# Performance work log

Hardware: AMD Instinct MI355X
Metric: run time of the kernel (lower is better)

## Reference

```python
"""Two-layer bidirectional hybrid encoder trunk with parallel head groups.

Each layer is a pre-RMSNorm residual block modulated by a per-sequence conditioning
vector c (adaLN shift / scale / gate). One combined input projection feeds three
parallel token mixers that all read the same modulated input:
  A) LongNet-style dilated sliding-window attention with ALiBi; three (window, dilation)
     branches (128,1), (512,4), (2048,16) merged by their softmax denominators,
  B) PoolFormer-style multi-scale centred mean pooling (windows 2,4,8,16) minus identity,
     per-group linear map and per-channel scale,
  C) NATTEN-style 2-D neighbourhood attention over a (ROWS x 64) token grid with a learned
     2-D relative position bias.
Mixer outputs are concatenated over head groups and sent through one output projection,
then a conditioned SwiGLU FFN follows. A final RMSNorm closes the trunk.

Inputs: x (BATCH, SEQ, D_MODEL), c (BATCH, D_MODEL), per-layer stacked weights.
Output: (BATCH, SEQ, D_MODEL).
"""
import jax, jax.numpy as jnp
from jax import lax
import numpy as np

D_MODEL = 1024
BATCH = 8
SEQ = 4096
DEPTH = 2

HEAD_DIM = 64
N_HEADS_A = 6
N_HEADS_C = 6
WIDTH_A = N_HEADS_A * HEAD_DIM
WIDTH_C = N_HEADS_C * HEAD_DIM
WIDTH_B = D_MODEL - WIDTH_A - WIDTH_C
POOL_WINDOWS = (2, 4, 8, 16)
N_POOL_GROUPS = len(POOL_WINDOWS)
POOL_GROUP_DIM = WIDTH_B // N_POOL_GROUPS
DILATED_CONFIGS = ((128, 1), (512, 4), (2048, 16))
GRID_W = 64
NA_ROWS_MAX = 8
NA_COLS = 16
D_FF = -(-(8 * D_MODEL) // (3 * 256)) * 256
PROJ_WIDTH = 3 * WIDTH_A + WIDTH_B + 3 * WIDTH_C
EPS = 1e-6
NEG = -1e30


def rmsnorm(x, g):
    xf = x.astype(jnp.float32)
    y = xf * lax.rsqrt(jnp.mean(xf * xf, axis=-1, keepdims=True) + EPS)
    return (y * g.astype(jnp.float32)).astype(x.dtype)


def to_heads(a, n_heads):
    b, s, _ = a.shape
    return a.reshape(b, s, n_heads, HEAD_DIM).transpose(0, 2, 1, 3)


def from_heads(a):
    b, h, s, d = a.shape
    return a.transpose(0, 2, 1, 3).reshape(b, s, h * d)


def dilated_window_branch(q, k, v, slopes, window, dil):
    """Bidirectional dilated window: query t attends to t + j*dil, |j| <= window/(2*dil).
    Positions are regrouped by t mod dil so the pattern becomes a banded window of
    +-half positions inside each residue subsequence, evaluated on 3-block bands.
    Returns normalised output (B,H,S,hd) and log-sum-exp (B,H,S), both float32."""
    B, H, S, hd = q.shape
    half = window // (2 * dil)
    blk = half
    chunk = dil * blk
    L = -(-S // chunk) * chunk
    n = L // dil
    nb = n // blk

    def prep(a):
        a = jnp.pad(a, ((0, 0), (0, 0), (0, L - S), (0, 0)))
        a = a.reshape(B, H, n, dil, hd).transpose(0, 1, 3, 2, 4)
        return a.reshape(B, H, dil, nb, blk, hd)

    def band(a):
        z = jnp.zeros_like(a[:, :, :, :1])
        prev = jnp.concatenate([z, a[:, :, :, :-1]], axis=3)
        nxt = jnp.concatenate([a[:, :, :, 1:], z], axis=3)
        return jnp.concatenate([prev, a, nxt], axis=4)

    qb = prep(q)
    kn = band(prep(k))
    vn = band(prep(v))

    qi = jnp.arange(nb)[:, None] * blk + jnp.arange(blk)[None, :]
    ki = (jnp.arange(nb)[:, None] - 1) * blk + jnp.arange(3 * blk)[None, :]
    rel = ki[:, None, :] - qi[:, :, None]
    kpos = ki[None] * dil + jnp.arange(dil)[:, None, None]
    kvalid = (ki >= 0)[None] & (kpos < S)
    allowed = (jnp.abs(rel) <= half)[None] & kvalid[:, :, None, :]
    dist = (jnp.abs(rel) * dil).astype(jnp.float32)

    s = jnp.einsum('bhrnqd,bhrnkd->bhrnqk', qb, kn,
                   preferred_element_type=jnp.float32) * (hd ** -0.5)
    s = s - slopes[None, :, None, None, None, None] * dist[None, None, None]
    s = jnp.where(allowed[None, None], s, NEG)
    m = jnp.max(s, axis=-1, keepdims=True)
    p = jnp.exp(s - m)
    den = jnp.sum(p, axis=-1)
    o = jnp.einsum('bhrnqk,bhrnkd->bhrnqd', p.astype(v.dtype), vn,
                   preferred_element_type=jnp.float32) / den[..., None]
    lse = m[..., 0] + jnp.log(den)
    o = o.reshape(B, H, dil, n, hd).transpose(0, 1, 3, 2, 4).reshape(B, H, L, hd)[:, :, :S]
    lse = lse.reshape(B, H, dil, n).transpose(0, 1, 3, 2).reshape(B, H, L)[:, :, :S]
    return o, lse


def dilated_mixture_attention(q, k, v):
    """LongNet mixture of dilations: branch outputs weighted by their softmax denominators."""
    n_h = q.shape[1]
    slopes = 2.0 ** (-8.0 * (jnp.arange(n_h, dtype=jnp.float32) + 1.0) / n_h)
    outs, lses = [], []
    for window, dil in DILATED_CONFIGS:
        o, lse = dilated_window_branch(q, k, v, slopes, window, dil)
        outs.append(o)
        lses.append(lse)
    w = jax.nn.softmax(jnp.stack(lses, axis=0), axis=0)
    return jnp.sum(w[..., None] * jnp.stack(outs, axis=0), axis=0)


def neighbourhood_attention(q, k, v, rpb):
    """2-D neighbourhood attention on the (ROWS, GRID_W) grid; window min(8,ROWS) x 16,
    clamped inside the grid; key/value rows gathered per query row; rpb (H, 15, 31)."""
    B, H, S, hd = q.shape
    R = S // GRID_W
    wr = min(NA_ROWS_MAX, R)
    q = q.reshape(B, H, R, GRID_W, hd)
    k = k.reshape(B, H, R, GRID_W, hd)
    v = v.reshape(B, H, R, GRID_W, hd)
    rows = jnp.arange(R)
    rstart = jnp.clip(rows - wr // 2, 0, R - wr)
    krow = rstart[:, None] + jnp.arange(wr)[None, :]
    kg = k[:, :, krow]
    vg = v[:, :, krow]
    cols = jnp.arange(GRID_W)
    cstart = jnp.clip(cols - NA_COLS // 2, 0, GRID_W - NA_COLS)
    col_in = (cols[None, :] >= cstart[:, None]) & (cols[None, :] < cstart[:, None] + NA_COLS)
    s = jnp.einsum('bhrqd,bhrikd->bhrqik', q, kg,
                   preferred_element_type=jnp.float32) * (hd ** -0.5)
    dr = krow - rows[:, None] + (NA_ROWS_MAX - 1)
    dc = jnp.clip(cols[None, :] - cols[:, None] + NA_COLS - 1, 0, 2 * NA_COLS - 2)
    bias = rpb[:, dr[:, None, :, None], dc[None, :, None, :]]
    s = s + bias[None].astype(jnp.float32)
    s = jnp.where(col_in[:, None, :], s, NEG)
    p = jax.nn.softmax(s, axis=(-2, -1))
    o = jnp.einsum('bhrqik,bhrikd->bhrqd', p.astype(v.dtype), vg,
                   preferred_element_type=jnp.float32)
    return o.reshape(B, H, S, hd)


def multiscale_pool(u, w_pool, pool_scale):
    """Centred mean pooling (valid positions only) minus identity, per-group linear, per-channel scale.
    u: (B,S,WIDTH_B); w_pool: (G,gd,gd); pool_scale: (WIDTH_B,)."""
    B, S, _ = u.shape
    uf = u.astype(jnp.float32)
    csum = jnp.concatenate([jnp.zeros((B, 1, WIDTH_B), jnp.float32), jnp.cumsum(uf, axis=1)], axis=1)
    t = jnp.arange(S)
    outs = []
    for g, w in enumerate(POOL_WINDOWS):
        lo = jnp.clip(t - w // 2, 0, S - 1)
        hi = jnp.clip(t + w // 2 - 1, 0, S - 1)
        seg = csum[:, :, g * POOL_GROUP_DIM:(g + 1) * POOL_GROUP_DIM]
        tot = seg[:, hi + 1] - seg[:, lo]
        cnt = (hi - lo + 1).astype(jnp.float32)
        outs.append(tot / cnt[None, :, None])
    pooled = jnp.concatenate(outs, axis=-1) - uf
    pooled = pooled.reshape(B, S, N_POOL_GROUPS, POOL_GROUP_DIM)
    y = jnp.einsum('bsgc,gcd->bsgd', pooled, w_pool.astype(jnp.float32)).reshape(B, S, WIDTH_B)
    return y * pool_scale.astype(jnp.float32)


def setup_inputs(seed: int = 0) -> dict:
    key = jax.random.key(seed)
    ks = jax.random.split(key, 16)
    f32 = jnp.float32
    nrm = lambda k, shape, sc: jax.random.normal(k, shape, f32) * sc
    return {
        "x": nrm(ks[0], (BATCH, SEQ, D_MODEL), 1.0),
        "c": nrm(ks[1], (BATCH, D_MODEL), 1.0),
        "w_ada": nrm(ks[2], (DEPTH, D_MODEL, 6 * D_MODEL), D_MODEL ** -0.5),
        "b_ada": nrm(ks[3], (DEPTH, 6 * D_MODEL), 0.02),
        "norm_mix": 1.0 + nrm(ks[4], (DEPTH, D_MODEL), 0.05),
        "w_in": nrm(ks[5], (DEPTH, D_MODEL, PROJ_WIDTH), D_MODEL ** -0.5),
        "norm_a_out": 1.0 + nrm(ks[6], (DEPTH, WIDTH_A), 0.05),
        "norm_c_out": 1.0 + nrm(ks[7], (DEPTH, WIDTH_C), 0.05),
        "w_pool": nrm(ks[8], (DEPTH, N_POOL_GROUPS, POOL_GROUP_DIM, POOL_GROUP_DIM), POOL_GROUP_DIM ** -0.5),
        "pool_scale": 1.0 + nrm(ks[9], (DEPTH, WIDTH_B), 0.1),
        "rpb": nrm(ks[10], (DEPTH, N_HEADS_C, 2 * NA_ROWS_MAX - 1, 2 * NA_COLS - 1), 0.1),
        "w_out": nrm(ks[11], (DEPTH, D_MODEL, D_MODEL), D_MODEL ** -0.5),
        "norm_ffn": 1.0 + nrm(ks[12], (DEPTH, D_MODEL), 0.05),
        "w_ffn_in": nrm(ks[13], (DEPTH, D_MODEL, 2 * D_FF), D_MODEL ** -0.5),
        "w_ffn_out": nrm(ks[14], (DEPTH, D_FF, D_MODEL), D_FF ** -0.5),
        "norm_final": 1.0 + nrm(ks[15], (D_MODEL,), 0.05),
    }


def reference(x, c, w_ada, b_ada, norm_mix, w_in, norm_a_out, norm_c_out, w_pool,
              pool_scale, rpb, w_out, norm_ffn, w_ffn_in, w_ffn_out, norm_final):
    dt = x.dtype
    c_act = jax.nn.silu(c)
    splits = np.cumsum([WIDTH_A, WIDTH_A, WIDTH_A, WIDTH_B, WIDTH_C, WIDTH_C]).tolist()
    for l in range(DEPTH):
        mod = c_act @ w_ada[l] + b_ada[l]
        sh1, sc1, g1, sh2, sc2, g2 = jnp.split(mod, 6, axis=-1)

        h = rmsnorm(x, norm_mix[l]) * (1.0 + sc1[:, None]) + sh1[:, None]
        z = h @ w_in[l]
        qa, ka, va, ub, qc, kc, vc = jnp.split(z, splits, axis=-1)

        oa = dilated_mixture_attention(to_heads(qa, N_HEADS_A), to_heads(ka, N_HEADS_A),
                                       to_heads(va, N_HEADS_A))
        oa = rmsnorm(from_heads(oa), norm_a_out[l]).astype(dt)
        ob = multiscale_pool(ub, w_pool[l], pool_scale[l]).astype(dt)
        oc = neighbourhood_attention(to_heads(qc, N_HEADS_C), to_heads(kc, N_HEADS_C),
                                     to_heads(vc, N_HEADS_C), rpb[l])
        oc = rmsnorm(from_heads(oc), norm_c_out[l]).astype(dt)

        mix = jnp.concatenate([oa, ob, oc], axis=-1) @ w_out[l]
        x = x + g1[:, None] * mix

        h2 = rmsnorm(x, norm_ffn[l]) * (1.0 + sc2[:, None]) + sh2[:, None]
        gate, up = jnp.split(h2 @ w_ffn_in[l], 2, axis=-1)
        ffn = (jax.nn.silu(gate) * up) @ w_ffn_out[l]
        x = x + g2[:, None] * ffn
    return rmsnorm(x, norm_final)
```

## Files before the change

### kernel.hip

```cpp
#include <hip/hip_runtime.h>
#include <hip/hip_cooperative_groups.h>
#include <cstdio>
#include <cstdint>
namespace cg = cooperative_groups;
#ifndef MK_PER_PHASE
#define MK_PER_PHASE 0
#endif
namespace pg8 {
#define PG8_LAS __attribute__((address_space(3)))
typedef unsigned short bf16_t;
typedef short bf16x8 __attribute__((ext_vector_type(8)));
typedef float f32x4 __attribute__((ext_vector_type(4)));
typedef unsigned u32x4 __attribute__((ext_vector_type(4)));
constexpr int BM = 256, BK = 64, HALF = 128, HTB = HALF * BK * 2  , STAGE_BYTES = 8 * HTB, NXCD = 8, WGM = 8;

__host__ __device__ __forceinline__ int lds_byte(int r, int c) { const int st = (r >> 4) * 2 + (c >> 5), rr = r & 15, cc = c & 31, ob = rr * 64 + cc * 2; return st * 1024 + (ob ^ (((ob >> 9) & 1) << 5)); }
__host__ __device__ __forceinline__ void stage_rc(int b, int& R, int& C) { const int st = b / 1024, sb = b % 1024, swz = sb ^ (((sb >> 9) & 1) << 5); R = (st >> 1) * 16 + swz / 64; C = (st & 1) * 32 + (swz % 64) / 2; }
__host__ __device__ __forceinline__ int perm32(int rho) { const int n = rho >> 4, i = rho & 15; return 8 * (i >> 2) + 4 * n + (i & 3); }

struct Unit { int pm, pn; };
struct Gemm { const bf16_t* A; const bf16_t* Bt; int M, N, K; };

struct StaticOrder {
    int nM, nN, nwg, G, c;
// ... 291 lines not shown
        red[(wave * 8 + 4) * 64 + lane] = acc4; red[(wave * 8 + 5) * 64 + lane] = acc5; red[(wave * 8 + 6) * 64 + lane] = acc6; red[(wave * 8 + 7) * 64 + lane] = acc7;
        __syncthreads();
        { const int b = wave; float s = 0.f;
#pragma unroll
          for (int w = 0; w < 8; ++w) s += red[(w * 8 + b) * 64 + lane];
          mod[((size_t)l * NB + b) * 6144 + col] = s + a.b_ada[(size_t)l * 6144 + col]; }
        __syncthreads();
    }
    LAS float* scr = (LAS float*)(lds + wave * 16384);
    const int gw = blockIdx.x * NWAVES + wave, NGW = gridDim.x * NWAVES;
    constexpr int I_IN = (DM / 64) * (PW / 32), I_OUT = (DM / 64) * (DM / 32), I_FI = (DM / 64) * (2 * FF / 32), I_FO = (FF / 64) * (DM / 32), I_L = I_IN + I_OUT + I_FI + I_FO;
    for (int it = gw; it < NLAYER * I_L; it += NGW) {
        const int l = it / I_L; int r = it % I_L;
        unsigned char* wl = a.ws + WS_W + (size_t)l * W_LAYER;
        if (r < I_IN) { transpose_item<false>(a.w_in + (size_t)l * DM * PW, DM, PW, (bf16_t*)(wl + W_IN), scr, r, lane); continue; } r -= I_IN;
        if (r < I_OUT) { transpose_item<false>(a.w_out + (size_t)l * DM * DM, DM, DM, (bf16_t*)(wl + W_OUT), scr, r, lane); continue; } r -= I_OUT;
        if (r < I_FI) { transpose_item<true>(a.w_ffn_in + (size_t)l * DM * 2 * FF, DM, 2 * FF, (bf16_t*)(wl + W_FI), scr, r, lane); continue; } r -= I_FI;
        transpose_item<false>(a.w_ffn_out + (size_t)l * FF * DM, FF, DM, (bf16_t*)(wl + W_FO), scr, r, lane);
    }
}

template <bool FINAL>
__device__ __forceinline__ void norm_rows(const float* X, const float* g, const float* sc, const float* sh, bf16_t* H, float* outF, int gw, int NGW, int lane) {
    for (int m = 2 * gw; m < MTOK; m += 2 * NGW) {
        const f32x4* xr = (const f32x4*)(X + (size_t)m * DM) + lane;
        f32x4 v[2][4]; float s0 = 0.f, s1 = 0.f;
#pragma unroll
        for (int j = 0; j < 4; ++j) { v[0][j] = xr[64 * j]; v[1][j] = xr[256 + 64 * j]; }
#pragma unroll
        for (int j = 0; j < 4; ++j) { s0 += (v[0][j][0] * v[0][j][0] + v[0][j][1] * v[0][j][1]) + (v[0][j][2] * v[0][j][2] + v[0][j][3] * v[0][j][3]);
                                      s1 += (v[1][j][0] * v[1][j][0] + v[1][j][1] * v[1][j][1]) + (v[1][j][2] * v[1][j][2] + v[1][j][3] * v[1][j][3]); }
        const float rstd0 = 1.0f / sqrtf(wave_sum(s0) * (1.0f / DM) + EPS), rstd1 = 1.0f / sqrtf(wave_sum(s1) * (1.0f / DM) + EPS);
        const int b = m >> 12;
#pragma unroll
        for (int j = 0; j < 4; ++j) { const int col = 4 * lane + 256 * j; const f32x4 gv = *(const f32x4*)(g + col);
            f32x4 y0 = v[0][j] * rstd0 * gv, y1 = v[1][j] * rstd1 * gv;
            if (FINAL) { *(f32x4*)(outF + (size_t)m * DM + col) = y0; *(f32x4*)(outF + (size_t)(m + 1) * DM + col) = y1; }
            else { const f32x4 scv = *(const f32x4*)(sc + (size_t)b * 6144 + col) + 1.0f, shv = *(const f32x4*)(sh + (size_t)b * 6144 + col);
                y0 = y0 * scv + shv; y1 = y1 * scv + shv; u32x2 w0, w1; w0.x = pk2(y0[0], y0[1]); w0.y = pk2(y0[2], y0[3]); w1.x = pk2(y1[0], y1[1]); w1.y = pk2(y1[2], y1[3]);
                *(u32x2*)(H + (size_t)m * DM + col) = w0; *(u32x2*)(H + (size_t)(m + 1) * DM + col) = w1; } }
    }
}


template <bool FINAL>
__device__ __forceinline__ void norm_rows_bf(const bf16_t* X, const float* g, const float* sc, const float* sh, bf16_t* H, float* outF, int gw, int NGW, int lane) {
    constexpr int NR = 4;
    u32x4 raw[NR][2], nxt[NR][2];
    { const int m = NR * gw; if (m < MTOK) { const u32x4* xr = (const u32x4*)(X + (size_t)m * DM) + lane;
#pragma unroll
        for (int r = 0; r < NR; ++r) { raw[r][0] = xr[128 * r]; raw[r][1] = xr[128 * r + 64]; } } }
    for (int m = NR * gw; m < MTOK; m += NR * NGW) {
        { const int mn = m + NR * NGW < MTOK ? m + NR * NGW : m; const u32x4* xn = (const u32x4*)(X + (size_t)mn * DM) + lane;
#pragma unroll
          for (int r = 0; r < NR; ++r) { nxt[r][0] = xn[128 * r]; nxt[r][1] = xn[128 * r + 64]; } }
        float ss[NR];
#pragma unroll
        for (int r = 0; r < NR; ++r) { ss[r] = 0.f;
#pragma unroll
            for (int j = 0; j < 2; ++j)
#pragma unroll
                for (int e = 0; e < 4; ++e) { const unsigned w = raw[r][j][e]; const float lo = bf_lo(w), hi = bf_hi(w); ss[r] += lo * lo + hi * hi; } }
        float rstd[NR];
#pragma unroll
        for (int r = 0; r < NR; ++r) rstd[r] = 1.0f / sqrtf(wave_sum(ss[r]) * (1.0f / DM) + EPS);
        const int b = m >> 12;
#pragma unroll
        for (int j = 0; j < 2; ++j) { const int col = 8 * lane + 512 * j;
            float gg[8], aa[8], bb[8];
#pragma unroll
            for (int q = 0; q < 2; ++q) { const f32x4 gv = *(const f32x4*)(g + col + 4 * q);
                f32x4 scv = (f32x4){0.f, 0.f, 0.f, 0.f}, shv = scv;
                if (!FINAL) { scv = *(const f32x4*)(sc + (size_t)b * 6144 + col + 4 * q); shv = *(const f32x4*)(sh + (size_t)b * 6144 + col + 4 * q); }
#pragma unroll
                for (int e = 0; e < 4; ++e) { gg[4 * q + e] = gv[e]; aa[4 * q + e] = 1.0f + scv[e]; bb[4 * q + e] = shv[e]; } }
#pragma unroll
            for (int r = 0; r < NR; ++r) {
                float y[8];
#pragma unroll
                for (int e = 0; e < 4; ++e) { const unsigned w = raw[r][j][e]; y[2 * e] = bf_lo(w) * rstd[r] * gg[2 * e]; y[2 * e + 1] = bf_hi(w) * rstd[r] * gg[2 * e + 1]; }
                if (!FINAL) {
#pragma unroll
                    for (int e = 0; e < 8; ++e) y[e] = y[e] * aa[e] + bb[e]; }
                if (FINAL) { float* o = outF + (size_t)(m + r) * DM + col; *(f32x4*)o = (f32x4){y[0], y[1], y[2], y[3]}; *(f32x4*)(o + 4) = (f32x4){y[4], y[5], y[6], y[7]}; }
                else { u32x4 w; w.x = pk2(y[0], y[1]); w.y = pk2(y[2], y[3]); w.z = pk2(y[4], y[5]); w.w = pk2(y[6], y[7]); *(u32x4*)(H + (size_t)(m + r) * DM + col) = w; } } }
#pragma unroll
        for (int r = 0; r < NR; ++r) { raw[r][0] = nxt[r][0]; raw[r][1] = nxt[r][1]; }
    }
}
#define LDS_BARRIER() asm volatile("s_waitcnt lgkmcnt(0)\n\ts_barrier" ::: "memory")
__device__ __forceinline__ void pool_phase(const Args& a, int l, LAS unsigned char* lds, int tid) {
    const bf16_t* UB = (const bf16_t*)(a.ws + WS_Z) + 6 * ZSEG; bf16_t* MIX = (bf16_t*)(a.ws + WS_MIX);
    constexpr int PLP = 528, WTP = 144;
    LAS bf16_t* us = (LAS bf16_t*)lds;
    LAS unsigned char* plb = lds + 40960;
    LAS unsigned char* wt = lds + 40960 + 64 * PLP;
    static_assert(40960 + 64 * PLP + 256 * WTP <= 131072, "pool LDS map");
    const int G = gridDim.x; int unit = blockIdx.x;
    if (unit >= 512) return;
    const int c = tid & 255, g = c >> 6, th = tid >> 8, hw = 1 << g;
    const int wave = tid >> 6, lane = tid & 63, r = lane & 31, hh = lane >> 5, mg = wave & 3, mt = wave >> 2;
    { const float* wp = a.w_pool + (size_t)l * 4 * 4096;
      for (int i = tid; i < 4 * 4096; i += NTHR) { const int gg = i >> 12, cc = (i >> 6) & 63, dd = i & 63; *(LAS bf16_t*)(wt + (gg * 64 + dd) * WTP + cc * 2) = (bf16_t)f2bf(wp[i]); } }
    const float psc0 = a.pool_scale[l * 256 + mg * 64 + r], psc1 = a.pool_scale[l * 256 + mg * 64 + 32 + r];
    u32x4 pre[5];
#define POOL_LOAD(unit_) do { const int b_ = (unit_) >> 6, t0_ = ((unit_) & 63) * 64; _Pragma("unroll") for (int i_ = 0; i_ < 5; ++i_) { const int q_ = tid + NTHR * i_, rr_ = q_ >> 5, ch_ = q_ & 31, t_ = t0_ - 8 + rr_; \
        pre[i_] = (u32x4){0u, 0u, 0u, 0u}; if (t_ >= 0 && t_ < SEQ) pre[i_] = *(const u32x4*)(UB + (size_t)(b_ * SEQ + t_) * 256 + ch_ * 8); } } while (0)
    POOL_LOAD(unit);
#define US(row_) __builtin_bit_cast(float, (unsigned)us[(row_) * 256 + c] << 16)
    for (; unit < 512; unit += G) {
        const int b = unit >> 6, t0 = (unit & 63) * 64;
        LDS_BARRIER();
#pragma unroll
        for (int i = 0; i < 5; ++i) { const int q = tid + NTHR * i, rr = q >> 5, ch = q & 31; *(LAS u32x4*)(us + rr * 256 + ch * 8) = pre[i]; }
        LDS_BARRIER();
        if (unit + G < 512) POOL_LOAD(unit + G);
        { const int tt0 = th * 32; float s = 0.f;
          for (int q = tt0 + 8 - hw; q <= tt0 + 8 + hw - 1; ++q) s += US(q);
          for (int tt = tt0; tt < tt0 + 32; tt += 4) {
              float av[4], bv[4], cv[4], ic[4];
#pragma unroll
              for (int e = 0; e < 4; ++e) { av[e] = US(tt + e + 8 + hw); bv[e] = US(tt + e + 8 - hw); cv[e] = US(tt + e + 8);
                  const int t = t0 + tt + e; int lo = t - hw; if (lo < 0) lo = 0; int hi = t + hw - 1; if (hi > SEQ - 1) hi = SEQ - 1; ic[e] = __builtin_amdgcn_rcpf((float)(hi - lo + 1)); }
#pragma unroll
              for (int e = 0; e < 4; ++e) { *(LAS bf16_t*)(plb + (tt + e) * PLP + c * 2) = (bf16_t)f2bf(s * ic[e] - cv[e]); s += av[e] - bv[e]; } } }
        LDS_BARRIER();
        {
          const LAS unsigned char* ap = plb + (32 * mt + r) * PLP + (mg * 64 + 8 * hh) * 2;
          const LAS unsigned char* bp = wt + (mg * 64 + r) * WTP + (8 * hh) * 2;
          f32x16 y0, y1;
#pragma unroll
          for (int i = 0; i < 16; ++i) { y0[i] = 0.f; y1[i] = 0.f; }
#pragma unroll
          for (int s4 = 0; s4 < 4; ++s4) { const bf16x8 af = *(const LAS bf16x8*)(ap + 32 * s4), b0 = *(const LAS bf16x8*)(bp + 32 * s4), b1 = *(const LAS bf16x8*)(bp + 32 * WTP + 32 * s4);
              y0 = __builtin_amdgcn_mfma_f32_32x32x16_bf16(af, b0, y0, 0, 0, 0); y1 = __builtin_amdgcn_mfma_f32_32x32x16_bf16(af, b1, y1, 0, 0, 0); }
          bf16_t* op = MIX + (size_t)(b * SEQ + t0 + 32 * mt + 4 * hh) * DM + 384 + mg * 64 + r;
#pragma unroll
          for (int i = 0; i < 16; ++i) { const int tk = (i & 3) + 8 * (i >> 2); op[(size_t)tk * DM] = (bf16_t)f2bf(y0[i] * psc0); op[(size_t)tk * DM + 32] = (bf16_t)f2bf(y1[i] * psc1); } }
    }
#undef US
#undef POOL_LOAD
    __syncthreads();
}

constexpr int VP = 144;
constexpr int KT_OFF = 0, VT_OFF = 384 * VP, RPB_OFF = 2 * 384 * VP, QT_OFF = 121856;
static_assert(RPB_OFF + 6 * 15 * 31 * 4 <= QT_OFF && QT_OFF + 256 * VP <= LDS_XB_OFF, "attention LDS map");
struct PassDesc { int mode, b, h, ls, res, i0, r0, sub; };
#define D_KRLO(d_) rstart_of((d_).r0)
#define D_KRHI(d_) (rstart_of((d_).r0 + 3) + 7)
__device__ __forceinline__ int rstart_of(int r) { int s = r - 4; return s < 0 ? 0 : (s > 56 ? 56 : s); }
__device__ __forceinline__ s16x4 vtr(const LAS unsigned char* p) { return __builtin_bit_cast(s16x4, __builtin_amdgcn_ds_read_tr16_b64_v4i16((LAS s16x4*)p)); }
constexpr int NA_UNITS = 48 * 3 * 16, NC_UNITS = 48 * 16;

__device__ __forceinline__ void get_pass(int s, int nA, PassDesc& d) {
    const int x = blockIdx.x & 7, li = blockIdx.x >> 3, G = gridDim.x; const bool xa = (G == 256);
    d.mode = 0; d.b = 0; d.h = 0; d.ls = 0; d.res = 0; d.i0 = 0; d.r0 = 0; d.sub = 0;
    if (s < nA) { const int ia = xa ? li + 32 * s : (int)blockIdx.x + s * G, bh = (xa ? 6 * x : 0) + ia / 48, u = ia % 48, br = u >> 4, q = u & 15; d.mode = 0; d.b = bh / 6; d.h = bh % 6; d.ls = 2 * br;
        const int cpr = 16 >> d.ls;
        d.res = q / cpr; d.i0 = (q % cpr) * 256; }
    else { const int c = s - nA, ic = xa ? li + 32 * (c >> 1) : (int)blockIdx.x + (c >> 1) * G, bh = (xa ? 6 * x : 0) + ic / 16, quad = ic & 15; d.mode = 1; d.b = bh / 6; d.h = bh % 6; d.sub = c & 1; d.r0 = 4 * quad; }
}
__device__ __forceinline__ int pass_qtok(const PassDesc& d, int wave, int lane) {
    const int r = lane & 31;
    return d.mode == 0 ? (((d.i0 + 32 * wave + r) << d.ls) + d.res) : ((d.r0 + 2 * (wave >> 2) + (r >> 4)) * 64 + 16 * (wave & 3) + (r & 15));
}
__device__ __forceinline__ void attn_load_kv(const PassDesc& d, const bf16_t* Z, int tid, u32x4 (&kr)[6], u32x4 (&vr)[6]) {
    const bf16_t* Kb = Z + (size_t)(d.mode == 0 ? 1 : 4) * ZSEG + (size_t)(d.b * 6 + d.h) * SEQ * 64;
    const int n = SEQ >> d.ls;
    int tq_ = tid; asm volatile("" : "+v"(tq_));
#pragma unroll
    for (int i = 0; i < 6; ++i) { const int q = tq_ + NTHR * i, row = q >> 3, ch = q & 7; int tok;
        if (d.mode == 0) { int j = d.i0 - 64 + row; j = j < 0 ? 0 : (j > n - 1 ? n - 1 : j); tok = (j << d.ls) + d.res; }
        else { const int krhi_ = D_KRHI(d); int kr_ = D_KRLO(d) + 6 * d.sub + (row >> 6); kr_ = kr_ > krhi_ ? krhi_ : kr_; tok = kr_ * 64 + (row & 63); }
        const bf16_t* p = Kb + tok * 64 + ch * 8; kr[i] = *(const u32x4*)p; vr[i] = *(const u32x4*)(p + ZSEG); }
}
__device__ __forceinline__ void attn_load_q(const PassDesc& d, const bf16_t* Z, int wave, int lane, bf16x8 (&qf)[4]) {
    const bf16_t* qp = Z + (size_t)(d.mode == 0 ? 0 : 3) * ZSEG + ((size_t)(d.b * 6 + d.h) * SEQ + pass_qtok(d, wave, lane)) * 64 + 8 * (lane >> 5);
#pragma unroll
    for (int s = 0; s < 4; ++s) qf[s] = *(const bf16x8*)(qp + 16 * s);
}
__device__ __forceinline__ void attn_stage(LAS unsigned char* lds, int tid, const u32x4 (&kr)[6], const u32x4 (&vr)[6], const bf16x8 (&qf)[4]) {
    { const int wave_ = tid >> 6, lane_ = tid & 63; LAS unsigned char* qp_ = lds + QT_OFF + (32 * wave_ + (lane_ & 31)) * VP + 16 * (lane_ >> 5);
#pragma unroll
// ... 88 lines not shown
    for (int st = 0; st < NST; ++st) { bool act;
        if (MODE == 0) { const int jb_ = d.i0 - 64 + 32 * (wave + st); act = !(jb_ + 31 < 0 || jb_ >= L.n); }
        else { const int kr_ = D_KRLO(d) + 6 * d.sub + st; act = !(kr_ > D_KRHI(d) || kr_ < wlo || kr_ > whi); }
        if (act) { s_lo = st < s_lo ? st : s_lo; s_hi = st + 1; } }
#pragma unroll 1
    for (int st = s_lo; st < s_hi; st += 2) {
        if (st + 1 < s_hi) attn_step<MODE, 2>(d, L, lds, rpbl, m, l, o0, o1, wave, lane, st);
        else attn_step<MODE, 1>(d, L, lds, rpbl, m, l, o0, o1, wave, lane, st);
    }
}
__device__ __forceinline__ void attn_final(const Args& a, const PassDesc& d, float m, float l, const f32x16& o0, const f32x16& o1, int wave, int lane) {
    const int hh = lane >> 5, tq = pass_qtok(d, wave, lane);
    const float lt = l + __shfl_xor(l, 32), inv = 1.0f / lt;
    const int slot = d.mode == 0 ? (d.ls >> 1) : 3;
    bf16_t* op = (bf16_t*)(a.ws + WS_OBR + (size_t)slot * OBR_STRIDE) + ((size_t)d.b * SEQ + tq) * 384 + d.h * 64 + 4 * hh;
#pragma unroll
    for (int g4 = 0; g4 < 4; ++g4) {
        u32x2 w0, w1; w0.x = pk2(o0[4 * g4] * inv, o0[4 * g4 + 1] * inv); w0.y = pk2(o0[4 * g4 + 2] * inv, o0[4 * g4 + 3] * inv);
        w1.x = pk2(o1[4 * g4] * inv, o1[4 * g4 + 1] * inv); w1.y = pk2(o1[4 * g4 + 2] * inv, o1[4 * g4 + 3] * inv);
        *(u32x2*)(op + 8 * g4) = w0; *(u32x2*)(op + 32 + 8 * g4) = w1; }
    if (d.mode == 0 && hh == 0) ((float*)(a.ws + WS_LSE))[((size_t)(d.ls >> 1) * MTOK + (size_t)d.b * SEQ + tq) * 6 + d.h] = (m + __log2f(lt)) * LN2;
}

__device__ __forceinline__ void phase_mix(const Args& a, int l, LAS unsigned char* lds, int tid, int lane, int wave) {
    pool_phase(a, l, lds, tid);
    LAS float* rpbl = (LAS float*)(lds + RPB_OFF);
    for (int i = tid; i < 6 * 15 * 31; i += NTHR) rpbl[i] = a.rpb[(size_t)l * 2790 + i] * LOG2E;
    const bf16_t* Z = (const bf16_t*)(a.ws + WS_Z);
    const int G = gridDim.x, bx = blockIdx.x;
    const int nA = (G == 256) ? 9 : (bx < NA_UNITS ? (NA_UNITS - bx + G - 1) / G : 0), nC = (G == 256) ? 3 : (bx < NC_UNITS ? (NC_UNITS - bx + G - 1) / G : 0), npass = nA + 2 * nC;
    PassDesc cur, nxt; u32x4 kr[6], vr[6]; bf16x8 qc[4];
    float m = -1e30f, lsum = 0.f; f32x16 o0, o1;
#pragma unroll
    for (int i = 0; i < 16; ++i) { o0[i] = 0.f; o1[i] = 0.f; }
    get_pass(0, nA, cur); nxt = cur;
    if (npass > 0) { attn_load_kv(cur, Z, tid, kr, vr); attn_load_q(cur, Z, wave, lane, qc); }
#pragma unroll 1
    for (int s = 0; s < npass; ++s) {
        LDS_BARRIER();
        attn_stage(lds, tid, kr, vr, qc);
        LDS_BARRIER();
        if (s + 1 < npass) { get_pass(s + 1, nA, nxt); attn_load_kv(nxt, Z, tid, kr, vr); attn_load_q(nxt, Z, wave, lane, qc); }
        if (cur.mode == 0 || cur.sub == 0) { m = -1e30f; lsum = 0.f;
#pragma unroll
            for (int i = 0; i < 16; ++i) { o0[i] = 0.f; o1[i] = 0.f; } }
        if (cur.mode == 0) attn_compute<0>(cur, lds, rpbl, m, lsum, o0, o1, wave, lane);
        else attn_compute<1>(cur, lds, rpbl, m, lsum, o0, o1, wave, lane);
        if (cur.mode == 0 || cur.sub == 1) attn_final(a, cur, m, lsum, o0, o1, wave, lane);
        cur = nxt;
    }
    __syncthreads();
}

__device__ __forceinline__ void phase_combine(const Args& a, int l, int lane, int gw, int NGW) {
    const bf16_t* __restrict__ OB = (const bf16_t*)(a.ws + WS_OBR); const float* __restrict__ LSE = (const float*)(a.ws + WS_LSE); bf16_t* __restrict__ MIX = (bf16_t*)(a.ws + WS_MIX);
    constexpr size_t OS = OBR_STRIDE / 2; constexpr int NT = 4;
    const bool act = lane < 48; const int ch = act ? 8 * lane : 0, hd = ch >> 6;
    float ga[8], gc[8];
    { const f32x4 a0 = *(const f32x4*)(a.norm_a_out + l * 384 + ch), a1 = *(const f32x4*)(a.norm_a_out + l * 384 + ch + 4), c0 = *(const f32x4*)(a.norm_c_out + l * 384 + ch), c1 = *(const f32x4*)(a.norm_c_out + l * 384 + ch + 4);
#pragma unroll
      for (int e = 0; e < 4; ++e) { ga[e] = a0[e]; ga[4 + e] = a1[e]; gc[e] = c0[e]; gc[4 + e] = c1[e]; } }
    for (int tok0 = NT * gw; tok0 < MTOK; tok0 += NT * NGW) {
        u32x4 w[NT][4]; float ls[NT][3];
#pragma unroll
        for (int t = 0; t < NT; ++t) { const size_t tok = tok0 + t;
#pragma unroll
            for (int br = 0; br < 4; ++br) w[t][br] = *(const u32x4*)(OB + br * OS + tok * 384 + ch);
#pragma unroll
            for (int br = 0; br < 3; ++br) ls[t][br] = LSE[((size_t)br * MTOK + tok) * 6 + hd]; }
#pragma unroll
        for (int t = 0; t < NT; ++t) { const size_t tok = tok0 + t;
            const float l0 = ls[t][0], l1 = ls[t][1], l2 = ls[t][2];
            const float mx = fmaxf(l0, fmaxf(l1, l2)), e0 = __expf(l0 - mx), e1 = __expf(l1 - mx), e2 = __expf(l2 - mx), inv = 1.0f / (e0 + e1 + e2);
            float va[8], vc[8]; float ssa = 0.f, ssc = 0.f;
#pragma unroll
            for (int e = 0; e < 4; ++e) { const unsigned w0 = w[t][0][e], w1 = w[t][1][e], w2 = w[t][2][e], w3 = w[t][3][e];
                va[2 * e] = (e0 * bf_lo(w0) + e1 * bf_lo(w1) + e2 * bf_lo(w2)) * inv; va[2 * e + 1] = (e0 * bf_hi(w0) + e1 * bf_hi(w1) + e2 * bf_hi(w2)) * inv;
                vc[2 * e] = bf_lo(w3); vc[2 * e + 1] = bf_hi(w3);
                ssa += va[2 * e] * va[2 * e] + va[2 * e + 1] * va[2 * e + 1]; ssc += vc[2 * e] * vc[2 * e] + vc[2 * e + 1] * vc[2 * e + 1]; }
            if (!act) { ssa = 0.f; ssc = 0.f; }
            const float ra = 1.0f / sqrtf(wave_sum(ssa) * (1.0f / 384.0f) + EPS), rc = 1.0f / sqrtf(wave_sum(ssc) * (1.0f / 384.0f) + EPS);
            if (act) { u32x4 oa, oc;
#pragma unroll
                for (int e = 0; e < 4; ++e) { oa[e] = pk2(va[2 * e] * ra * ga[2 * e], va[2 * e + 1] * ra * ga[2 * e + 1]); oc[e] = pk2(vc[2 * e] * rc * gc[2 * e], vc[2 * e + 1] * rc * gc[2 * e + 1]); }
                *(u32x4*)(MIX + tok * DM + ch) = oa; *(u32x4*)(MIX + tok * DM + 640 + ch) = oc; } }
// ... 2 lines not shown

#define XB_TMO      128
#define XB_XCNT(j)  (256  + 64 * (j))
#define XB_XSUB(j)  (1280 + 64 * (j))
#define XB_XGEN(j)  (2304 + 64 * (j))
#define XB_TOP      3328
#define XB_TOPGEN   3392
#define XCD_BAR_WORDS 3456
#define XB_SPIN_CAP (1u << 18)

__device__ __forceinline__ unsigned xb_ld(unsigned* p)              { return __hip_atomic_load(p, __ATOMIC_RELAXED, __HIP_MEMORY_SCOPE_AGENT); }
__device__ __forceinline__ unsigned xb_add(unsigned* p, unsigned v) { return __hip_atomic_fetch_add(p, v, __ATOMIC_RELAXED, __HIP_MEMORY_SCOPE_AGENT); }
__device__ __forceinline__ unsigned xb_xcc_id() { return (unsigned)__builtin_amdgcn_s_getreg((3 << 11) | 20) & 0xFu; }
#define XB_SPIN(cond, bar) do { unsigned _sp = 0; while (cond) { __builtin_amdgcn_s_sleep(1); \
    if ((++_sp & 255u) == 0u) { if (xb_ld(&(bar)[XB_TMO])) break; if (_sp > XB_SPIN_CAP) { atomicAdd(&(bar)[XB_TMO], 1u); break; } } } } while (0)

struct XcdBarrier {
    unsigned* bar; unsigned x;
    volatile LAS unsigned* st;
};

__device__ __forceinline__ XcdBarrier xcd_barrier_post(unsigned* bar, volatile LAS unsigned* st) {
    XcdBarrier b; b.bar = bar; b.x = xb_xcc_id(); b.st = st;
    if (threadIdx.x == 0) (void)xb_add(&bar[XB_XCNT(b.x)], 1u);
    return b;
}
__device__ __forceinline__ void xcd_barrier_complete(unsigned* bar, unsigned x, unsigned& nloc, unsigned& nx) {
    const unsigned G = gridDim.x * gridDim.y * gridDim.z;
    unsigned sum, cnt, mine, sp = 0u;
    for (;;) {
        sum = 0u; cnt = 0u; mine = 0u;
#pragma unroll
        for (unsigned j = 0; j < 16; ++j) { const unsigned c = xb_ld(&bar[XB_XCNT(j)]); sum += c; cnt += (c > 0u) ? 1u : 0u; mine = (j == x) ? c : mine; }
        if (sum == G) break;
        __builtin_amdgcn_s_sleep(1);
        if ((++sp & 255u) == 0u) { if (xb_ld(&bar[XB_TMO])) break; if (sp > XB_SPIN_CAP) { atomicAdd(&bar[XB_TMO], 1u); break; } }
    }
    nloc = mine > 0u ? mine : 1u; nx = cnt > 0u ? cnt : 1u;
}

__device__ __forceinline__ void xcd_barrier(const XcdBarrier& b) {
    asm volatile("s_waitcnt vmcnt(0)" ::: "memory");
    __syncthreads();
    if (threadIdx.x == 0) {
        unsigned* bar = b.bar;
        __builtin_amdgcn_s_waitcnt(0);
        unsigned nloc = b.st[0], nx = b.st[1];
        if (nloc == 0u) { xcd_barrier_complete(bar, b.x, nloc, nx); b.st[0] = nloc; b.st[1] = nx; }
        const unsigned old = xb_add(&bar[XB_XSUB(b.x)], 1u);
        const unsigned gen = old / nloc;
        if (old + 1u == (gen + 1u) * nloc) {
            __builtin_amdgcn_fence(__ATOMIC_RELEASE, "agent");
            asm volatile("s_waitcnt vmcnt(0)" ::: "memory");
            const unsigned og = xb_add(&bar[XB_TOP], 1u);
            const unsigned tg = og / nx;
            if (og + 1u == (tg + 1u) * nx) xb_add(&bar[XB_TOPGEN], 1u);
            else XB_SPIN(xb_ld(&bar[XB_TOPGEN]) == tg, bar);
            __builtin_amdgcn_fence(__ATOMIC_ACQUIRE, "agent");
            xb_add(&bar[XB_XGEN(b.x)], 1u);
            asm volatile("s_waitcnt vmcnt(0)" ::: "memory");
        } else {
            XB_SPIN(xb_ld(&bar[XB_XGEN(b.x)]) == gen, bar);
            __builtin_amdgcn_fence(__ATOMIC_ACQUIRE, "agent");
            asm volatile("s_waitcnt vmcnt(0)" ::: "memory");
        }
    }
    __syncthreads();
}
#ifndef PH_MASK
#define PH_MASK 0x3ff
#endif
#ifndef REP_MASK
#define REP_MASK 0
#endif
constexpr unsigned REPM = REP_MASK;
constexpr unsigned PHM = PH_MASK;
constexpr int N_PHASES = 18;
__global__ void __launch_bounds__(NTHR, 2) fwd_mega(Args a) {
    extern __shared__ __attribute__((aligned(16))) unsigned char lds_raw[];
    LAS unsigned char* lds = (LAS unsigned char*)lds_raw;
    const int n_it = (a.ph_hi - a.ph_lo) * (REPM ? 2 : 1);
    volatile LAS unsigned* xst = (volatile LAS unsigned*)(lds + LDS_XB_OFF);
    if (threadIdx.x < 2) xst[threadIdx.x] = 0u;
    __syncthreads();
    if (a.ph_lo < 0) cg::this_grid().sync();
    const XcdBarrier xbar = xcd_barrier_post((unsigned*)(a.ws + WS_BAR), xst);
    for (int it = 0; it < n_it; ++it) {
        const int ph = a.ph_lo + (REPM ? (it >> 1) : it);
        if (REPM && (it & 1) && !((ph >= 1 && ph < N_PHASES - 1 && ((REPM >> ((ph - 1) & 7)) & 1u)) || (ph == 0 && (REPM & 0x100u)))) continue;
        const bool dummy = REPM && (it & 1);
        if (it > 0) xcd_barrier(xbar);
        int tid = threadIdx.x; asm volatile("" : "+v"(tid));
        const int lane = tid & 63, wave = __builtin_amdgcn_readfirstlane(tid >> 6);
        const int gw = blockIdx.x * NWAVES + wave, NGW = gridDim.x * NWAVES;
        if (ph == 0) { if (PHM & 1) phase_p0(a, lds, tid, lane, wave); continue; }
        if (ph == N_PHASES - 1) { if (PHM & 2) norm_rows_bf<true>((const bf16_t*)(a.ws + WS_X), a.norm_final, nullptr, nullptr, nullptr, a.out, gw, NGW, lane); continue; }
        const int l = (ph - 1) >> 3, k = (ph - 1) & 7;
        const float* modl = (const float*)(a.ws + WS_MOD) + (size_t)l * NB * 6144;
        bf16_t* H = (bf16_t*)(a.ws + WS_H); bf16_t* Z = (bf16_t*)(a.ws + WS_Z); bf16_t* MIX = (bf16_t*)(a.ws + WS_MIX); bf16_t* ACT = (bf16_t*)(a.ws + WS_ACT);
        const unsigned char* wl = a.ws + WS_W + (size_t)l * W_LAYER;
        bf16_t* XS = (bf16_t*)(a.ws + WS_X);
        if (k == 0) { if (PHM & 4) { if (l == 0) norm_rows<false>(a.x, a.norm_mix + l * DM, modl + 1024, modl, H, nullptr, gw, NGW, lane);
                                         else norm_rows_bf<false>(XS, a.norm_mix + l * DM, modl + 1024, modl, H, nullptr, gw, NGW, lane); } }
        else if (k == 1) { if (PHM & 8) { pg8::Gemm g{H, (const bf16_t*)(wl + W_IN), MTOK, PW, DM}; pg8::StaticOrder S; S.init(MTOK, PW, gridDim.x, blockIdx.x);
            pg8::EpiZH E{Z}; pg8::gemm_phase<pg8::EpiZH, pg8::StaticOrder, true, true>(lds, g, S, E, tid); } }
        else if (k == 2) { if (PHM & 16) phase_mix(a, l, lds, tid, lane, wave); }
        else if (k == 3) { if (PHM & 32) phase_combine(a, l, lane, gw, NGW); }
        else if (k == 4) { if (PHM & 64) { pg8::Gemm g{MIX, (const bf16_t*)(wl + W_OUT), MTOK, DM, DM}; pg8::StaticOrder S; S.init(MTOK, DM, gridDim.x, blockIdx.x);
            if (l == 0) { pg8::EpiResid<true> E{a.x, dummy ? (bf16_t*)(a.ws + 337 * MiB) : XS, modl + 2048}; pg8::gemm_phase<pg8::EpiResid<true>, pg8::StaticOrder, true, true>(lds, g, S, E, tid); }
            else { pg8::EpiResid<false> E{XS, XS, modl + 2048}; pg8::gemm_phase<pg8::EpiResid<false>, pg8::StaticOrder, true, true>(lds, g, S, E, tid); } } }
        else if (k == 5) { if (PHM & 128) norm_rows_bf<false>(XS, a.norm_ffn + l * DM, modl + 4096, modl + 3072, H, nullptr, gw, NGW, lane); }
        else if (k == 6) { if (PHM & 256) { pg8::Gemm g{H, (const bf16_t*)(wl + W_FI), MTOK, 2 * FF, DM}; pg8::StaticOrder S; S.init(MTOK, 2 * FF, gridDim.x, blockIdx.x);
            pg8::EpiSwiGLU E{ACT, FF}; pg8::gemm_phase<pg8::EpiSwiGLU, pg8::StaticOrder, true, true>(lds, g, S, E, tid); } }
        else { if (PHM & 512) { pg8::Gemm g{ACT, (const bf16_t*)(wl + W_FO), MTOK, DM, FF}; pg8::StaticOrder S; S.init(MTOK, DM, gridDim.x, blockIdx.x);
            pg8::EpiResid<false> E{XS, dummy ? (bf16_t*)(a.ws + 337 * MiB) : XS, modl + 5120}; pg8::gemm_phase<pg8::EpiResid<false>, pg8::StaticOrder, true, true>(lds, g, S, E, tid); } }
    }
}

extern "C" void kernel_launch(void* const* d_in, const int* in_sizes, int n_in, void* d_out, int out_size, void* d_ws, size_t ws_size, hipStream_t stream) {
    static int grid = 0;
    if (grid == 0) {
        if (n_in != 16 || out_size != MTOK * DM || ws_size < WS_END) { fprintf(stderr, "kernel_launch: unexpected shapes (n_in %d out %d ws %zu)\n", n_in, out_size, ws_size); grid = -1; return; }
        int dev = 0, cus = 0, per_cu = 0;
        hipGetDevice(&dev); hipDeviceGetAttribute(&cus, hipDeviceAttributeMultiprocessorCount, dev);
        if (hipFuncSetAttribute((const void*)fwd_mega, hipFuncAttributeMaxDynamicSharedMemorySize, LDS_BYTES) != hipSuccess) { fprintf(stderr, "kernel_launch: hipFuncSetAttribute failed\n"); grid = -1; return; }
        if (hipOccupancyMaxActiveBlocksPerMultiprocessor(&per_cu, (const void*)fwd_mega, NTHR, LDS_BYTES) != hipSuccess || per_cu < 1) { fprintf(stderr, "kernel_launch: occupancy query says %d\n", per_cu); per_cu = 1; }
        (void)hipGetLastError();
        grid = cus * (per_cu > 1 ? 1 : per_cu);
    }
    if (grid < 0) return;
    if (hipMemsetAsync((char*)d_ws + WS_BAR, 0, 16384, stream) != hipSuccess) { fprintf(stderr, "kernel_launch: memset of the barrier words failed\n"); return; }
    Args a{};
    a.x = (const float*)d_in[0]; a.c = (const float*)d_in[1]; a.w_ada = (const float*)d_in[2]; a.b_ada = (const float*)d_in[3]; a.norm_mix = (const float*)d_in[4];
    a.w_in = (const float*)d_in[5]; a.norm_a_out = (const float*)d_in[6]; a.norm_c_out = (const float*)d_in[7]; a.w_pool = (const float*)d_in[8]; a.pool_scale = (const float*)d_in[9];
    a.rpb = (const float*)d_in[10]; a.w_out = (const float*)d_in[11]; a.norm_ffn = (const float*)d_in[12]; a.w_ffn_in = (const float*)d_in[13]; a.w_ffn_out = (const float*)d_in[14];
    a.norm_final = (const float*)d_in[15]; a.out = (float*)d_out; a.ws = (unsigned char*)d_ws;
#if MK_PER_PHASE
// ... 10 lines not shown
```

Measured before the change: 1.989 ms.

## Use XCD-local barriers with virtual block ids that keep phase data XCD-resident

Each block derives a virtual block id from its arrival order on its XCD's counter. Work in every phase (norms, pooling, attention, combine and GEMM tile order) is remapped so that each XCD handles a contiguous token range. When the grid is the regular 256 blocks evenly split across 8 XCDs, later phase boundaries use a barrier local to the XCD instead of a grid-wide one. This avoids cross-XCD synchronisation and improves L2 locality. Correctness now depends on every cross-phase dependency staying inside one XCD, which the GEMM tile order and the attention/pool mappings must all guarantee; a wrong mapping would race silently.

```diff
diff --git a/kernel.hip b/kernel.hip
--- a/kernel.hip
+++ b/kernel.hip
@@ -337,7 +337,8 @@
 
 template <bool FINAL>
 __device__ __forceinline__ void norm_rows(const float* X, const float* g, const float* sc, const float* sh, bf16_t* H, float* outF, int gw, int NGW, int lane) {
-    for (int m = 2 * gw; m < MTOK; m += 2 * NGW) {
+    for (int cj = 0; 16 * (gw + NGW * (cj >> 3)) < MTOK; ++cj) {
+        const int m = 16 * (gw + NGW * (cj >> 3)) + 2 * (cj & 7);
         const f32x4* xr = (const f32x4*)(X + (size_t)m * DM) + lane;
         f32x4 v[2][4]; float s0 = 0.f, s1 = 0.f;
 #pragma unroll
@@ -362,11 +363,14 @@
 __device__ __forceinline__ void norm_rows_bf(const bf16_t* X, const float* g, const float* sc, const float* sh, bf16_t* H, float* outF, int gw, int NGW, int lane) {
     constexpr int NR = 4;
     u32x4 raw[NR][2], nxt[NR][2];
-    { const int m = NR * gw; if (m < MTOK) { const u32x4* xr = (const u32x4*)(X + (size_t)m * DM) + lane;
+    static_assert(NR == 4, "row chunking below assumes 4 rows per iteration");
+#define NRB_ROW(cj_) (16 * (gw + NGW * ((cj_) >> 2)) + NR * ((cj_) & 3))
+    { const int m = NRB_ROW(0); if (m < MTOK) { const u32x4* xr = (const u32x4*)(X + (size_t)m * DM) + lane;
 #pragma unroll
         for (int r = 0; r < NR; ++r) { raw[r][0] = xr[128 * r]; raw[r][1] = xr[128 * r + 64]; } } }
-    for (int m = NR * gw; m < MTOK; m += NR * NGW) {
-        { const int mn = m + NR * NGW < MTOK ? m + NR * NGW : m; const u32x4* xn = (const u32x4*)(X + (size_t)mn * DM) + lane;
+    for (int cj = 0; NRB_ROW(cj) < MTOK; ++cj) {
+        const int m = NRB_ROW(cj);
+        { const int mn = NRB_ROW(cj + 1) < MTOK ? NRB_ROW(cj + 1) : m; const u32x4* xn = (const u32x4*)(X + (size_t)mn * DM) + lane;
 #pragma unroll
           for (int r = 0; r < NR; ++r) { nxt[r][0] = xn[128 * r]; nxt[r][1] = xn[128 * r + 64]; } }
         float ss[NR];
@@ -402,17 +406,19 @@
 #pragma unroll
         for (int r = 0; r < NR; ++r) { raw[r][0] = nxt[r][0]; raw[r][1] = nxt[r][1]; }
     }
+#undef NRB_ROW
 }
 #define LDS_BARRIER() asm volatile("s_waitcnt lgkmcnt(0)\n\ts_barrier" ::: "memory")
-__device__ __forceinline__ void pool_phase(const Args& a, int l, LAS unsigned char* lds, int tid) {
+__device__ __forceinline__ void pool_phase(const Args& a, int l, LAS unsigned char* lds, int tid, int vb) {
     const bf16_t* UB = (const bf16_t*)(a.ws + WS_Z) + 6 * ZSEG; bf16_t* MIX = (bf16_t*)(a.ws + WS_MIX);
     constexpr int PLP = 528, WTP = 144;
     LAS bf16_t* us = (LAS bf16_t*)lds;
     LAS unsigned char* plb = lds + 40960;
     LAS unsigned char* wt = lds + 40960 + 64 * PLP;
     static_assert(40960 + 64 * PLP + 256 * WTP <= 131072, "pool LDS map");
-    const int G = gridDim.x; int unit = blockIdx.x;
-    if (unit >= 512) return;
+    const int G = gridDim.x; const bool xa = (G == 256);
+    int unit = xa ? (vb & 7) * 64 + (vb >> 3) : vb; const int ustep = xa ? 32 : G, uend = xa ? (vb & 7) * 64 + 64 : 512;
+    if (unit >= uend) return;
     const int c = tid & 255, g = c >> 6, th = tid >> 8, hw = 1 << g;
     const int wave = tid >> 6, lane = tid & 63, r = lane & 31, hh = lane >> 5, mg = wave & 3, mt = wave >> 2;
     { const float* wp = a.w_pool + (size_t)l * 4 * 4096;
@@ -423,13 +429,13 @@
         pre[i_] = (u32x4){0u, 0u, 0u, 0u}; if (t_ >= 0 && t_ < SEQ) pre[i_] = *(const u32x4*)(UB + (size_t)(b_ * SEQ + t_) * 256 + ch_ * 8); } } while (0)
     POOL_LOAD(unit);
 #define US(row_) __builtin_bit_cast(float, (unsigned)us[(row_) * 256 + c] << 16)
-    for (; unit < 512; unit += G) {
+    for (; unit < uend; unit += ustep) {
         const int b = unit >> 6, t0 = (unit & 63) * 64;
         LDS_BARRIER();
 #pragma unroll
         for (int i = 0; i < 5; ++i) { const int q = tid + NTHR * i, rr = q >> 5, ch = q & 31; *(LAS u32x4*)(us + rr * 256 + ch * 8) = pre[i]; }
         LDS_BARRIER();
-        if (unit + G < 512) POOL_LOAD(unit + G);
+        if (unit + ustep < uend) POOL_LOAD(unit + ustep);
         { const int tt0 = th * 32; float s = 0.f;
           for (int q = tt0 + 8 - hw; q <= tt0 + 8 + hw - 1; ++q) s += US(q);
           for (int tt = tt0; tt < tt0 + 32; tt += 4) {
@@ -468,13 +474,13 @@
 __device__ __forceinline__ s16x4 vtr(const LAS unsigned char* p) { return __builtin_bit_cast(s16x4, __builtin_amdgcn_ds_read_tr16_b64_v4i16((LAS s16x4*)p)); }
 constexpr int NA_UNITS = 48 * 3 * 16, NC_UNITS = 48 * 16;
 
-__device__ __forceinline__ void get_pass(int s, int nA, PassDesc& d) {
-    const int x = blockIdx.x & 7, li = blockIdx.x >> 3, G = gridDim.x; const bool xa = (G == 256);
+__device__ __forceinline__ void get_pass(int s, int nA, PassDesc& d, int vb) {
+    const int x = vb & 7, li = vb >> 3, G = gridDim.x; const bool xa = (G == 256);
     d.mode = 0; d.b = 0; d.h = 0; d.ls = 0; d.res = 0; d.i0 = 0; d.r0 = 0; d.sub = 0;
-    if (s < nA) { const int ia = xa ? li + 32 * s : (int)blockIdx.x + s * G, bh = (xa ? 6 * x : 0) + ia / 48, u = ia % 48, br = u >> 4, q = u & 15; d.mode = 0; d.b = bh / 6; d.h = bh % 6; d.ls = 2 * br;
+    if (s < nA) { const int ia = xa ? li + 32 * s : vb + s * G, bh = (xa ? 6 * x : 0) + ia / 48, u = ia % 48, br = u >> 4, q = u & 15; d.mode = 0; d.b = bh / 6; d.h = bh % 6; d.ls = 2 * br;
         const int cpr = 16 >> d.ls;
         d.res = q / cpr; d.i0 = (q % cpr) * 256; }
-    else { const int c = s - nA, ic = xa ? li + 32 * (c >> 1) : (int)blockIdx.x + (c >> 1) * G, bh = (xa ? 6 * x : 0) + ic / 16, quad = ic & 15; d.mode = 1; d.b = bh / 6; d.h = bh % 6; d.sub = c & 1; d.r0 = 4 * quad; }
+    else { const int c = s - nA, ic = xa ? li + 32 * (c >> 1) : vb + (c >> 1) * G, bh = (xa ? 6 * x : 0) + ic / 16, quad = ic & 15; d.mode = 1; d.b = bh / 6; d.h = bh % 6; d.sub = c & 1; d.r0 = 4 * quad; }
 }
 __device__ __forceinline__ int pass_qtok(const PassDesc& d, int wave, int lane) {
     const int r = lane & 31;
@@ -609,25 +615,25 @@
     if (d.mode == 0 && hh == 0) ((float*)(a.ws + WS_LSE))[((size_t)(d.ls >> 1) * MTOK + (size_t)d.b * SEQ + tq) * 6 + d.h] = (m + __log2f(lt)) * LN2;
 }
 
-__device__ __forceinline__ void phase_mix(const Args& a, int l, LAS unsigned char* lds, int tid, int lane, int wave) {
-    pool_phase(a, l, lds, tid);
+__device__ __forceinline__ void phase_mix(const Args& a, int l, LAS unsigned char* lds, int tid, int lane, int wave, int vb) {
+    pool_phase(a, l, lds, tid, vb);
     LAS float* rpbl = (LAS float*)(lds + RPB_OFF);
     for (int i = tid; i < 6 * 15 * 31; i += NTHR) rpbl[i] = a.rpb[(size_t)l * 2790 + i] * LOG2E;
     const bf16_t* Z = (const bf16_t*)(a.ws + WS_Z);
-    const int G = gridDim.x, bx = blockIdx.x;
+    const int G = gridDim.x, bx = vb;
     const int nA = (G == 256) ? 9 : (bx < NA_UNITS ? (NA_UNITS - bx + G - 1) / G : 0), nC = (G == 256) ? 3 : (bx < NC_UNITS ? (NC_UNITS - bx + G - 1) / G : 0), npass = nA + 2 * nC;
     PassDesc cur, nxt; u32x4 kr[6], vr[6]; bf16x8 qc[4];
     float m = -1e30f, lsum = 0.f; f32x16 o0, o1;
 #pragma unroll
     for (int i = 0; i < 16; ++i) { o0[i] = 0.f; o1[i] = 0.f; }
-    get_pass(0, nA, cur); nxt = cur;
+    get_pass(0, nA, cur, vb); nxt = cur;
     if (npass > 0) { attn_load_kv(cur, Z, tid, kr, vr); attn_load_q(cur, Z, wave, lane, qc); }
 #pragma unroll 1
     for (int s = 0; s < npass; ++s) {
         LDS_BARRIER();
         attn_stage(lds, tid, kr, vr, qc);
         LDS_BARRIER();
-        if (s + 1 < npass) { get_pass(s + 1, nA, nxt); attn_load_kv(nxt, Z, tid, kr, vr); attn_load_q(nxt, Z, wave, lane, qc); }
+        if (s + 1 < npass) { get_pass(s + 1, nA, nxt, vb); attn_load_kv(nxt, Z, tid, kr, vr); attn_load_q(nxt, Z, wave, lane, qc); }
         if (cur.mode == 0 || cur.sub == 0) { m = -1e30f; lsum = 0.f;
 #pragma unroll
             for (int i = 0; i < 16; ++i) { o0[i] = 0.f; o1[i] = 0.f; } }
@@ -647,7 +653,8 @@
     { const f32x4 a0 = *(const f32x4*)(a.norm_a_out + l * 384 + ch), a1 = *(const f32x4*)(a.norm_a_out + l * 384 + ch + 4), c0 = *(const f32x4*)(a.norm_c_out + l * 384 + ch), c1 = *(const f32x4*)(a.norm_c_out + l * 384 + ch + 4);
 #pragma unroll
       for (int e = 0; e < 4; ++e) { ga[e] = a0[e]; ga[4 + e] = a1[e]; gc[e] = c0[e]; gc[4 + e] = c1[e]; } }
-    for (int tok0 = NT * gw; tok0 < MTOK; tok0 += NT * NGW) {
+    for (int cj = 0; 16 * (gw + NGW * (cj >> 2)) < MTOK; ++cj) {
+        const int tok0 = 16 * (gw + NGW * (cj >> 2)) + NT * (cj & 3);
         u32x4 w[NT][4]; float ls[NT][3];
 #pragma unroll
         for (int t = 0; t < NT; ++t) { const size_t tok = tok0 + t;
@@ -696,10 +703,10 @@
 
 __device__ __forceinline__ XcdBarrier xcd_barrier_post(unsigned* bar, volatile LAS unsigned* st) {
     XcdBarrier b; b.bar = bar; b.x = xb_xcc_id(); b.st = st;
-    if (threadIdx.x == 0) (void)xb_add(&bar[XB_XCNT(b.x)], 1u);
+    if (threadIdx.x == 0) st[2] = xb_add(&bar[XB_XCNT(b.x)], 1u);
     return b;
 }
-__device__ __forceinline__ void xcd_barrier_complete(unsigned* bar, unsigned x, unsigned& nloc, unsigned& nx) {
+__device__ __forceinline__ void xcd_barrier_complete(unsigned* bar, unsigned x, unsigned& nloc, unsigned& nx, unsigned& reg) {
     const unsigned G = gridDim.x * gridDim.y * gridDim.z;
     unsigned sum, cnt, mine, sp = 0u;
     for (;;) {
@@ -711,6 +718,10 @@
         if ((++sp & 255u) == 0u) { if (xb_ld(&bar[XB_TMO])) break; if (sp > XB_SPIN_CAP) { atomicAdd(&bar[XB_TMO], 1u); break; } }
     }
     nloc = mine > 0u ? mine : 1u; nx = cnt > 0u ? cnt : 1u;
+    { unsigned ok = (sum == G && G == 256u && x < 8u) ? 1u : 0u;
+#pragma unroll
+      for (unsigned j = 0; j < 16; ++j) { const unsigned c = xb_ld(&bar[XB_XCNT(j)]); if (c != (j < 8u ? 32u : 0u)) ok = 0u; }
+      reg = ok; }
 }
 
 __device__ __forceinline__ void xcd_barrier(const XcdBarrier& b) {
@@ -720,7 +731,7 @@
         unsigned* bar = b.bar;
         __builtin_amdgcn_s_waitcnt(0);
         unsigned nloc = b.st[0], nx = b.st[1];
-        if (nloc == 0u) { xcd_barrier_complete(bar, b.x, nloc, nx); b.st[0] = nloc; b.st[1] = nx; }
+        if (nloc == 0u) { unsigned reg = 0u; xcd_barrier_complete(bar, b.x, nloc, nx, reg); b.st[0] = nloc; b.st[1] = nx; b.st[3] = reg; }
         const unsigned old = xb_add(&bar[XB_XSUB(b.x)], 1u);
         const unsigned gen = old / nloc;
         if (old + 1u == (gen + 1u) * nloc) {
@@ -741,6 +752,23 @@
     }
     __syncthreads();
 }
+
+__device__ __forceinline__ void xcd_barrier_local(const XcdBarrier& b) {
+    asm volatile("s_waitcnt vmcnt(0)" ::: "memory");
+    __syncthreads();
+    if (threadIdx.x == 0) {
+        unsigned* bar = b.bar;
+        __builtin_amdgcn_s_waitcnt(0);
+        const unsigned nloc = b.st[0];
+        const unsigned old = xb_add(&bar[XB_XSUB(b.x)], 1u);
+        const unsigned gen = old / nloc;
+        if (old + 1u == (gen + 1u) * nloc) xb_add(&bar[XB_XGEN(b.x)], 1u);
+        else XB_SPIN(xb_ld(&bar[XB_XGEN(b.x)]) == gen, bar);
+        __builtin_amdgcn_fence(__ATOMIC_ACQUIRE, "agent");
+        asm volatile("s_waitcnt vmcnt(0)" ::: "memory");
+    }
+    __syncthreads();
+}
 #ifndef PH_MASK
 #define PH_MASK 0x3ff
 #endif
@@ -755,7 +783,7 @@
     LAS unsigned char* lds = (LAS unsigned char*)lds_raw;
     const int n_it = (a.ph_hi - a.ph_lo) * (REPM ? 2 : 1);
     volatile LAS unsigned* xst = (volatile LAS unsigned*)(lds + LDS_XB_OFF);
-    if (threadIdx.x < 2) xst[threadIdx.x] = 0u;
+    if (threadIdx.x < 4) xst[threadIdx.x] = 0u;
     __syncthreads();
     if (a.ph_lo < 0) cg::this_grid().sync();
     const XcdBarrier xbar = xcd_barrier_post((unsigned*)(a.ws + WS_BAR), xst);
@@ -763,10 +791,13 @@
         const int ph = a.ph_lo + (REPM ? (it >> 1) : it);
         if (REPM && (it & 1) && !((ph >= 1 && ph < N_PHASES - 1 && ((REPM >> ((ph - 1) & 7)) & 1u)) || (ph == 0 && (REPM & 0x100u)))) continue;
         const bool dummy = REPM && (it & 1);
-        if (it > 0) xcd_barrier(xbar);
+        if (it == 1) xcd_barrier(xbar);
+        const bool regular = it >= 1 && __builtin_amdgcn_readfirstlane((int)xst[3]) != 0;
+        if (it > 1) { if (regular) xcd_barrier_local(xbar); else xcd_barrier(xbar); }
+        const int vb = regular ? __builtin_amdgcn_readfirstlane((int)(xst[2] * 8u + xbar.x)) : (int)blockIdx.x;
         int tid = threadIdx.x; asm volatile("" : "+v"(tid));
         const int lane = tid & 63, wave = __builtin_amdgcn_readfirstlane(tid >> 6);
-        const int gw = blockIdx.x * NWAVES + wave, NGW = gridDim.x * NWAVES;
+        const int NGW = gridDim.x * NWAVES, gw = (gridDim.x == 256) ? 256 * (vb & 7) + 8 * (vb >> 3) + wave : vb * NWAVES + wave;
         if (ph == 0) { if (PHM & 1) phase_p0(a, lds, tid, lane, wave); continue; }
         if (ph == N_PHASES - 1) { if (PHM & 2) norm_rows_bf<true>((const bf16_t*)(a.ws + WS_X), a.norm_final, nullptr, nullptr, nullptr, a.out, gw, NGW, lane); continue; }
         const int l = (ph - 1) >> 3, k = (ph - 1) & 7;
@@ -776,17 +807,17 @@
         bf16_t* XS = (bf16_t*)(a.ws + WS_X);
         if (k == 0) { if (PHM & 4) { if (l == 0) norm_rows<false>(a.x, a.norm_mix + l * DM, modl + 1024, modl, H, nullptr, gw, NGW, lane);
                                          else norm_rows_bf<false>(XS, a.norm_mix + l * DM, modl + 1024, modl, H, nullptr, gw, NGW, lane); } }
-        else if (k == 1) { if (PHM & 8) { pg8::Gemm g{H, (const bf16_t*)(wl + W_IN), MTOK, PW, DM}; pg8::StaticOrder S; S.init(MTOK, PW, gridDim.x, blockIdx.x);
+        else if (k == 1) { if (PHM & 8) { pg8::Gemm g{H, (const bf16_t*)(wl + W_IN), MTOK, PW, DM}; pg8::StaticOrder S; S.init(MTOK, PW, gridDim.x, vb);
             pg8::EpiZH E{Z}; pg8::gemm_phase<pg8::EpiZH, pg8::StaticOrder, true, true>(lds, g, S, E, tid); } }
-        else if (k == 2) { if (PHM & 16) phase_mix(a, l, lds, tid, lane, wave); }
+        else if (k == 2) { if (PHM & 16) phase_mix(a, l, lds, tid, lane, wave, vb); }
         else if (k == 3) { if (PHM & 32) phase_combine(a, l, lane, gw, NGW); }
-        else if (k == 4) { if (PHM & 64) { pg8::Gemm g{MIX, (const bf16_t*)(wl + W_OUT), MTOK, DM, DM}; pg8::StaticOrder S; S.init(MTOK, DM, gridDim.x, blockIdx.x);
+        else if (k == 4) { if (PHM & 64) { pg8::Gemm g{MIX, (const bf16_t*)(wl + W_OUT), MTOK, DM, DM}; pg8::StaticOrder S; S.init(MTOK, DM, gridDim.x, vb);
             if (l == 0) { pg8::EpiResid<true> E{a.x, dummy ? (bf16_t*)(a.ws + 337 * MiB) : XS, modl + 2048}; pg8::gemm_phase<pg8::EpiResid<true>, pg8::StaticOrder, true, true>(lds, g, S, E, tid); }
             else { pg8::EpiResid<false> E{XS, XS, modl + 2048}; pg8::gemm_phase<pg8::EpiResid<false>, pg8::StaticOrder, true, true>(lds, g, S, E, tid); } } }
         else if (k == 5) { if (PHM & 128) norm_rows_bf<false>(XS, a.norm_ffn + l * DM, modl + 4096, modl + 3072, H, nullptr, gw, NGW, lane); }
-        else if (k == 6) { if (PHM & 256) { pg8::Gemm g{H, (const bf16_t*)(wl + W_FI), MTOK, 2 * FF, DM}; pg8::StaticOrder S; S.init(MTOK, 2 * FF, gridDim.x, blockIdx.x);
+        else if (k == 6) { if (PHM & 256) { pg8::Gemm g{H, (const bf16_t*)(wl + W_FI), MTOK, 2 * FF, DM}; pg8::StaticOrder S; S.init(MTOK, 2 * FF, gridDim.x, vb);
             pg8::EpiSwiGLU E{ACT, FF}; pg8::gemm_phase<pg8::EpiSwiGLU, pg8::StaticOrder, true, true>(lds, g, S, E, tid); } }
-        else { if (PHM & 512) { pg8::Gemm g{ACT, (const bf16_t*)(wl + W_FO), MTOK, DM, FF}; pg8::StaticOrder S; S.init(MTOK, DM, gridDim.x, blockIdx.x);
+        else { if (PHM & 512) { pg8::Gemm g{ACT, (const bf16_t*)(wl + W_FO), MTOK, DM, FF}; pg8::StaticOrder S; S.init(MTOK, DM, gridDim.x, vb);
             pg8::EpiResid<false> E{XS, dummy ? (bf16_t*)(a.ws + 337 * MiB) : XS, modl + 5120}; pg8::gemm_phase<pg8::EpiResid<false>, pg8::StaticOrder, true, true>(lds, g, S, E, tid); } }
     }
 }
```

Measured after the change: 1.938 ms. -2.6%, faster.
